# Kernel optimization log

Measured on AMD Instinct MI355X. Metric: run time of the kernel, lower is better.

Reference implementation:

```python
"""Hybrid bidirectional encoder trunk with parallel head groups (Hymba-style).

Two request groups share the same parameter arrays:
  x_prompt (BATCH, SEQ, D_MODEL), p_prompt (DEPTH, BATCH, SEQ, PLE_DIM) -> y_prompt (BATCH, SEQ, D_MODEL)
  x_sample (DEC_BATCH, DEC_SEQ, D_MODEL), p_sample (DEPTH, DEC_BATCH, DEC_SEQ, PLE_DIM) -> y_sample (DEC_BATCH, DEC_SEQ, D_MODEL)
Each layer: RMSNorm -> one combined input projection whose columns are partitioned among three mixers
(windowed GQA with per-head sink and shared T5 relative bias; short gated convolution; bidirectional RG-LRU),
each branch multiplied by its own SiLU gate path, concatenated -> one output projection -> residual add;
then a sigmoid-gated per-layer input embedding is added to the residual. Final RMSNorm.
"""
import math
import jax, jax.numpy as jnp
from jax import lax
import numpy as np

D_MODEL = 2048
BATCH = 2
SEQ = 8192
DEPTH = 2
DEC_BATCH = 8
DEC_SEQ = 2048

N_HEADS = 8
N_KV_HEADS = 2
HEAD_DIM = 128
Q_GROUP = N_HEADS // N_KV_HEADS
ATTN_WIDTH = N_HEADS * HEAD_DIM
KV_WIDTH = N_KV_HEADS * HEAD_DIM
WINDOW = 128
BLOCK = 128
N_BUCKETS = 32
MAX_DISTANCE = 128
CONV_WIDTH = D_MODEL // 4
CONV_K = 3
LRU_WIDTH = D_MODEL // 4
LRU_HEADS = 4
LRU_BLOCK = LRU_WIDTH // LRU_HEADS
LRU_CONV_K = 4
LRU_C = 8.0
MIX_WIDTH = ATTN_WIDTH + CONV_WIDTH + LRU_WIDTH
IN_SPLITS = (ATTN_WIDTH, KV_WIDTH, KV_WIDTH, ATTN_WIDTH,
             CONV_WIDTH, CONV_WIDTH, CONV_WIDTH, CONV_WIDTH,
             LRU_WIDTH, LRU_WIDTH)
IN_WIDTH = sum(IN_SPLITS)
PLE_DIM = 256
NORM_EPS = 1e-6
NEG_INF = -1e30


def _rmsnorm(x, g):
    x32 = x.astype(jnp.float32)
    y = x32 * lax.rsqrt(jnp.mean(x32 * x32, axis=-1, keepdims=True) + NORM_EPS)
    return (y * g.astype(jnp.float32)).astype(x.dtype)


def _t5_bucket(rel):
    half = N_BUCKETS // 2
    max_exact = half // 2
    ret = jnp.where(rel > 0, half, 0).astype(jnp.int32)
    n = jnp.abs(rel)
    nf = jnp.maximum(n, 1).astype(jnp.float32)
    large = max_exact + (jnp.log(nf / max_exact) / math.log(MAX_DISTANCE / max_exact)
                         * (half - max_exact)).astype(jnp.int32)
    large = jnp.minimum(large, half - 1)
    return ret + jnp.where(n < max_exact, n, large)


def _depthwise_conv(x, w, pad):
    c = x.shape[-1]
    return lax.conv_general_dilated(
        x, w[:, None, :].astype(x.dtype), window_strides=(1,), padding=[pad],
        dimension_numbers=('NWC', 'WIO', 'NWC'), feature_group_count=c)


def _windowed_gqa(q, k, v, rel_table, sink):
    b, s = q.shape[0], q.shape[1]
    nb = s // BLOCK
    qb = q.reshape(b, nb, BLOCK, N_KV_HEADS, Q_GROUP, HEAD_DIM)

    def band(t):
        tp = jnp.pad(t, ((0, 0), (BLOCK, BLOCK), (0, 0)))
        tp = tp.reshape(b, nb + 2, BLOCK, N_KV_HEADS, HEAD_DIM)
        return jnp.concatenate([tp[:, :-2], tp[:, 1:-1], tp[:, 2:]], axis=2)

    kb, vb = band(k), band(v)
    scores = jnp.einsum('bnqkgd,bnckd->bnkgqc', qb, kb).astype(jnp.float32) * (HEAD_DIM ** -0.5)
    q_off = jnp.arange(BLOCK, dtype=jnp.int32)[:, None]
    c_off = jnp.arange(3 * BLOCK, dtype=jnp.int32)[None, :]
    rel = c_off - BLOCK - q_off
    bias = rel_table.astype(jnp.float32)[_t5_bucket(rel)]
    bias = jnp.transpose(bias, (2, 0, 1)).reshape(N_KV_HEADS, Q_GROUP, BLOCK, 3 * BLOCK)
    key_pos = jnp.arange(nb, dtype=jnp.int32)[:, None] * BLOCK - BLOCK + c_off
    valid = (jnp.abs(rel) <= WINDOW)[None] & ((key_pos >= 0) & (key_pos < s))[:, None, :]
    scores = jnp.where(valid[None, :, None, None], scores + bias, NEG_INF)
    sink32 = sink.astype(jnp.float32).reshape(N_KV_HEADS, Q_GROUP, 1, 1)
    m = jnp.maximum(jnp.max(scores, axis=-1, keepdims=True), sink32)
    e = jnp.exp(scores - m)
    den = jnp.sum(e, axis=-1, keepdims=True) + jnp.exp(sink32 - m)
    probs = (e / den).astype(v.dtype)
    out = jnp.einsum('bnkgqc,bnckd->bnqkgd', probs, vb)
    return out.reshape(b, s, ATTN_WIDTH)


def _lin_combine(left, right):
    a_l, b_l = left
    a_r, b_r = right
    return a_l * a_r, a_r * b_l + b_r


def _rglru_direction(x, conv_w, conv_b, w_a, b_a, w_i, b_i, lam, pad, reverse):
    b, s = x.shape[0], x.shape[1]
    xc = _depthwise_conv(x, conv_w, pad) + conv_b.astype(x.dtype)
    xh = xc.reshape(b, s, LRU_HEADS, LRU_BLOCK)
    r = jax.nn.sigmoid(jnp.einsum('bshi,hij->bshj', xh, w_a).reshape(b, s, LRU_WIDTH).astype(jnp.float32)
                       + b_a.astype(jnp.float32))
    i = jax.nn.sigmoid(jnp.einsum('bshi,hij->bshj', xh, w_i).reshape(b, s, LRU_WIDTH).astype(jnp.float32)
                       + b_i.astype(jnp.float32))
    log_a = -LRU_C * r * jax.nn.softplus(-lam.astype(jnp.float32))
    a = jnp.exp(log_a)
    u = jnp.sqrt(-jnp.expm1(2.0 * log_a)) * (i * xc.astype(jnp.float32))
    _, hs = lax.associative_scan(_lin_combine, (a, u), reverse=reverse, axis=1)
    return hs


def _layer(h, p, norm_g, w_in, w_out, rel_table, sink, conv_w, lru_conv_w, lru_conv_b,
           lru_w_a, lru_b_a, lru_w_i, lru_b_i, lru_L, ple_norm, ple_w_gate, ple_w_proj):
    u = _rmsnorm(h, norm_g)
    z = jnp.einsum('bsd,de->bse', u, w_in)
    idx = np.cumsum(IN_SPLITS)[:-1].tolist()
    q, k, v, g_attn, c_b, c_c, c_x, g_conv, x_lru, g_lru = jnp.split(z, idx, axis=-1)
    y_attn = _windowed_gqa(q, k, v, rel_table, sink) * jax.nn.silu(g_attn)
    y_conv = c_b * _depthwise_conv(c_c * c_x, conv_w, (1, 1)) * jax.nn.silu(g_conv)
    y_fwd = _rglru_direction(x_lru, lru_conv_w[0], lru_conv_b[0], lru_w_a[0], lru_b_a[0],
                             lru_w_i[0], lru_b_i[0], lru_L[0], (LRU_CONV_K - 1, 0), False)
    y_bwd = _rglru_direction(x_lru, lru_conv_w[1], lru_conv_b[1], lru_w_a[1], lru_b_a[1],
                             lru_w_i[1], lru_b_i[1], lru_L[1], (0, LRU_CONV_K - 1), True)
    y_lru = (y_fwd + y_bwd).astype(h.dtype) * jax.nn.silu(g_lru)
    mix = jnp.concatenate([y_attn, y_conv, y_lru], axis=-1)
    h = h + jnp.einsum('bse,ed->bsd', mix, w_out)
    gate = jax.nn.sigmoid(jnp.einsum('bsd,de->bse', _rmsnorm(h, ple_norm), ple_w_gate))
    return h + gate * jnp.einsum('bsp,pd->bsd', p, ple_w_proj)


def _trunk(x, p, norm_mix, w_in, w_out, rel_bias, attn_sink, conv_w, lru_conv_w, lru_conv_b,
           lru_w_a, lru_b_a, lru_w_i, lru_b_i, lru_L, ple_norm, ple_w_gate, ple_w_proj, final_norm):
    h = x
    for l in range(DEPTH):
        h = _layer(h, p[l], norm_mix[l], w_in[l], w_out[l], rel_bias, attn_sink[l], conv_w[l],
                   lru_conv_w[l], lru_conv_b[l], lru_w_a[l], lru_b_a[l], lru_w_i[l], lru_b_i[l],
                   lru_L[l], ple_norm[l], ple_w_gate[l], ple_w_proj[l])
    return _rmsnorm(h, final_norm)


def setup_inputs(seed: int = 0) -> dict:
    key = jax.random.key(seed)
    ks = jax.random.split(key, 24)
    f32 = jnp.float32

    def nrm(k, shape, scale):
        return scale * jax.random.normal(k, shape, f32)

    a0 = jax.random.uniform(ks[16], (DEPTH, 2, LRU_WIDTH), f32, 0.9, 0.999)
    s0 = a0 ** (1.0 / LRU_C)
    lru_L = jnp.log(s0) - jnp.log1p(-s0)
    return {
        'x_prompt': nrm(ks[0], (BATCH, SEQ, D_MODEL), 1.0),
        'x_sample': nrm(ks[1], (DEC_BATCH, DEC_SEQ, D_MODEL), 1.0),
        'p_prompt': nrm(ks[2], (DEPTH, BATCH, SEQ, PLE_DIM), 1.0),
        'p_sample': nrm(ks[3], (DEPTH, DEC_BATCH, DEC_SEQ, PLE_DIM), 1.0),
        'norm_mix': 1.0 + nrm(ks[4], (DEPTH, D_MODEL), 0.02),
        'w_in': nrm(ks[5], (DEPTH, D_MODEL, IN_WIDTH), D_MODEL ** -0.5),
        'w_out': nrm(ks[6], (DEPTH, MIX_WIDTH, D_MODEL), MIX_WIDTH ** -0.5),
        'rel_bias': nrm(ks[7], (N_BUCKETS, N_HEADS), 0.5),
        'attn_sink': nrm(ks[8], (DEPTH, N_HEADS), 0.5),
        'conv_w': nrm(ks[9], (DEPTH, CONV_K, CONV_WIDTH), CONV_K ** -0.5),
        'lru_conv_w': nrm(ks[10], (DEPTH, 2, LRU_CONV_K, LRU_WIDTH), LRU_CONV_K ** -0.5),
        'lru_conv_b': nrm(ks[11], (DEPTH, 2, LRU_WIDTH), 0.02),
        'lru_w_a': nrm(ks[12], (DEPTH, 2, LRU_HEADS, LRU_BLOCK, LRU_BLOCK), LRU_BLOCK ** -0.5),
        'lru_b_a': nrm(ks[13], (DEPTH, 2, LRU_WIDTH), 0.1),
        'lru_w_i': nrm(ks[14], (DEPTH, 2, LRU_HEADS, LRU_BLOCK, LRU_BLOCK), LRU_BLOCK ** -0.5),
        'lru_b_i': nrm(ks[15], (DEPTH, 2, LRU_WIDTH), 0.1),
        'lru_L': lru_L,
        'ple_norm': 1.0 + nrm(ks[17], (DEPTH, D_MODEL), 0.02),
        'ple_w_gate': nrm(ks[18], (DEPTH, D_MODEL, D_MODEL), D_MODEL ** -0.5),
        'ple_w_proj': nrm(ks[19], (DEPTH, PLE_DIM, D_MODEL), PLE_DIM ** -0.5),
        'final_norm': 1.0 + nrm(ks[20], (D_MODEL,), 0.02),
    }


def reference(x_prompt, x_sample, p_prompt, p_sample, norm_mix, w_in, w_out, rel_bias, attn_sink,
              conv_w, lru_conv_w, lru_conv_b, lru_w_a, lru_b_a, lru_w_i, lru_b_i, lru_L,
              ple_norm, ple_w_gate, ple_w_proj, final_norm):
    y_prompt = _trunk(x_prompt, p_prompt, norm_mix, w_in, w_out, rel_bias, attn_sink, conv_w,
                      lru_conv_w, lru_conv_b, lru_w_a, lru_b_a, lru_w_i, lru_b_i, lru_L,
                      ple_norm, ple_w_gate, ple_w_proj, final_norm)
    y_sample = _trunk(x_sample, p_sample, norm_mix, w_in, w_out, rel_bias, attn_sink, conv_w,
                      lru_conv_w, lru_conv_b, lru_w_a, lru_b_a, lru_w_i, lru_b_i, lru_L,
                      ple_norm, ple_w_gate, ple_w_proj, final_norm)
    return (y_prompt, y_sample)
```

## Files before the change

kernel.hip:

```cpp
#include <hip/hip_runtime.h>
#include <hip/hip_cooperative_groups.h>
#include <cstdio>
#include <cstdint>
namespace cg = cooperative_groups;
namespace pg8 {
#define PG8_LAS __attribute__((address_space(3)))
typedef unsigned short bf16_t;
typedef short bf16x8 __attribute__((ext_vector_type(8)));
typedef float f32x4 __attribute__((ext_vector_type(4)));
typedef unsigned u32x4 __attribute__((ext_vector_type(4)));
constexpr int BM = 256, BK = 64, HALF = 128, HTB = HALF * BK * 2  , STAGE_BYTES = 8 * HTB, NXCD = 8, WGM = 8;

__host__ __device__ __forceinline__ int lds_byte(int r, int c) { const int st = (r >> 4) * 2 + (c >> 5), rr = r & 15, cc = c & 31, ob = rr * 64 + cc * 2; return st * 1024 + (ob ^ (((ob >> 9) & 1) << 5)); }
__host__ __device__ __forceinline__ void stage_rc(int b, int& R, int& C) { const int st = b / 1024, sb = b % 1024, swz = sb ^ (((sb >> 9) & 1) << 5); R = (st >> 1) * 16 + swz / 64; C = (st & 1) * 32 + (swz % 64) / 2; }
__host__ __device__ __forceinline__ int perm32(int rho) { const int n = rho >> 4, i = rho & 15; return 8 * (i >> 2) + 4 * n + (i & 3); }

struct Unit { int pm, pn; };
struct Gemm { const bf16_t* A; const bf16_t* Bt; int M, N, K; };

struct StaticOrder {
    int nM, nN, nwg, G, c;
    __host__ __device__ void init(int M, int N, int G_, int c_) { nM = M / BM; nN = N / BM; nwg = nM * nN; G = G_; c = c_; }
    __host__ __device__ bool next(int i, Unit& u) const {
        const long L = (long)i * G + c; if (L >= nwg) return false;
// ... 139 lines not shown
        for (int t = 0; t < nt; t += 2) {
            const bool last = (t == nt - 2);
            const char* a1 = cA + (size_t)(t + 1) * kstep;
            const char* a2 = last ? nA : cA + (size_t)(t + 2) * kstep; const char* b2 = last ? nB : cB + (size_t)(t + 2) * kstep;
            const char* a3 = a2 + kstep; const char* b3 = b2 + kstep;
            if (last && has_next) S.a_ready(nxt);
            if constexpr (SP2) {
            PG8_LDB(B0, 0, 0); PG8_LDB(B1, 0, 1); PG8_SCHED; PG8_LDA(At, 0, 0); PG8_STAGE(PG8_SA(1, 1), a1 + hstep, voffA);
            PG8_WAIT_V(8); PG8_WAIT_L(0); PG8_BAR; PG8_MMA(0, 0, At, B0); PG8_MMA(0, 1, At, B1); PG8_BAR; PG8_SCHED;
            PG8_LDA(At, 0, 1); PG8_STAGE(PG8_SB(0, 0), b2, voffB); PG8_STAGE(PG8_SB(0, 1), b2 + hstep, voffB); PG8_STAGE(PG8_SA(0, 0), a2, voffA);
            PG8_WAIT_V(8); PG8_WAIT_L(0); PG8_BAR; PG8_MMA(1, 0, At, B0); PG8_MMA(1, 1, At, B1); PG8_BAR; PG8_SCHED;
            PG8_LDB(B0, 1, 0); PG8_LDB(B1, 1, 1); PG8_SCHED; PG8_LDA(At, 1, 0); PG8_STAGE(PG8_SA(0, 1), a2 + hstep, voffA);
            PG8_WAIT_V(8); PG8_WAIT_L(0); PG8_BAR; PG8_MMA(0, 0, At, B0); PG8_MMA(0, 1, At, B1); PG8_BAR; PG8_SCHED;
            PG8_LDA(At, 1, 1); PG8_STAGE(PG8_SB(1, 0), b3, voffB); PG8_STAGE(PG8_SB(1, 1), b3 + hstep, voffB); PG8_STAGE(PG8_SA(1, 0), a3, voffA);
            PG8_WAIT_V(8); PG8_WAIT_L(0); PG8_BAR; PG8_MMA(1, 0, At, B0); PG8_MMA(1, 1, At, B1); PG8_BAR; PG8_SCHED;
            } else {
            PG8_LDB(B0, 0, 0); PG8_SCHED; PG8_LDA(At, 0, 0); PG8_STAGE(PG8_SA(1, 1), a1 + hstep, voffA);
            PG8_WAIT_L(8); PG8_BAR; PG8_WAIT_L(0); PG8_MMA(0, 0, At, B0); PG8_BAR; PG8_SCHED;
            PG8_LDB(B1, 0, 1); PG8_STAGE(PG8_SB(0, 0), b2, voffB);
            PG8_BAR; PG8_WAIT_L(0); PG8_MMA(0, 1, At, B1); PG8_BAR;
            PG8_LDA(At, 0, 1); PG8_STAGE(PG8_SA(0, 0), a2, voffA);
            PG8_BAR; PG8_WAIT_L(0); PG8_MMA(1, 0, At, B0); PG8_BAR; PG8_SCHED;
            PG8_STAGE(PG8_SB(0, 1), b2 + hstep, voffB);
            PG8_WAIT_V(6); PG8_BAR; PG8_MMA(1, 1, At, B1); PG8_BAR;
            PG8_LDB(B0, 1, 0); PG8_SCHED; PG8_LDA(At, 1, 0); PG8_STAGE(PG8_SA(0, 1), a2 + hstep, voffA);
            PG8_WAIT_L(8); PG8_BAR; PG8_WAIT_L(0); PG8_MMA(0, 0, At, B0); PG8_BAR; PG8_SCHED;
            PG8_LDB(B1, 1, 1); PG8_STAGE(PG8_SB(1, 0), b3, voffB);
            PG8_BAR; PG8_WAIT_L(0); PG8_MMA(0, 1, At, B1); PG8_BAR;
            PG8_LDA(At, 1, 1); PG8_STAGE(PG8_SA(1, 0), a3, voffA);
            PG8_BAR; PG8_WAIT_L(0); PG8_MMA(1, 0, At, B0); PG8_BAR; PG8_SCHED;
            PG8_STAGE(PG8_SB(1, 1), b3 + hstep, voffB);
            PG8_WAIT_V(6); PG8_BAR; PG8_MMA(1, 1, At, B1); PG8_BAR;
            }
        }
        if constexpr (ALIGN_EPI) { if (wr == 0) PG8_BAR; }
        if constexpr (!Epi::AFTER_DRAIN) { E(acc, cur, wr, wc, fr, fq); S.done(cur); }
        if (!has_next) break;
#pragma unroll
        for (int a = 0; a < 2; ++a)
#pragma unroll
            for (int b = 0; b < 2; ++b)
#pragma unroll
                for (int m = 0; m < 4; ++m)
#pragma unroll
                    for (int n = 0; n < 2; ++n) acc[a][b][m][n] = (f32x4){0.f, 0.f, 0.f, 0.f};
        cur = nxt; cA = nA; cB = nB; ++ui;
        if constexpr (ALIGN_EPI) { if (wr == 1) PG8_BAR; }
    }
    PG8_WAIT_V(0);
    if constexpr (!ALIGN_EPI) { if (wr == 0) PG8_BAR; }
    PG8_BAR;
    if constexpr (Epi::AFTER_DRAIN) { E.fused(acc, cur, wr, wc, fr, fq, lds, wid, lane); S.done(cur); }
#undef PG8_SA
#undef PG8_SB
#undef PG8_STAGE
#undef PG8_LDA
#undef PG8_LDB
#undef PG8_MMA
#undef PG8_WAIT_V
#undef PG8_WAIT_L
#undef PG8_BAR
#undef PG8_SCHED
}
}
#define LAS __attribute__((address_space(3)))
typedef unsigned short bf16;
typedef unsigned v4u __attribute__((ext_vector_type(4)));
typedef unsigned v2u __attribute__((ext_vector_type(2)));
typedef float v2f __attribute__((ext_vector_type(2)));
typedef float f32x4 __attribute__((ext_vector_type(4)));
typedef float f32x16 __attribute__((ext_vector_type(16)));
typedef short bf16x8 __attribute__((ext_vector_type(8)));
typedef short s16x4 __attribute__((ext_vector_type(4)));
constexpr int MTOK = 32768, DMOD = 2048, NZ = 5632, PLE = 256, NCHUNK = MTOK / 128;
constexpr int ZQ = 0, ZK = 1024, ZV = 1280, ZGA = 1536, ZCB = 2560, ZCC = 3072, ZCX = 3584, ZGC = 4096, ZXL = 4608, ZGL = 5120;
constexpr float LOG2E = 1.4426950408889634f;
constexpr int NWAVES = 8, NTHR = 512;
constexpr int LDS_BYTES = 147456;
constexpr size_t MiB = 1u << 20;
constexpr size_t WS_SSQ = 0;
constexpr size_t WS_AGG = 1 * MiB;
constexpr size_t WS_WL = 3 * MiB;
constexpr size_t WS_WPROJ = 4 * MiB;
constexpr size_t WS_WIN = 8 * MiB;
constexpr size_t WS_WOUT = 52 * MiB;
constexpr size_t WS_WGATE = 68 * MiB;
constexpr size_t WS_PB = 84 * MiB;
constexpr size_t WS_HBA = 116 * MiB;
constexpr size_t WS_HBB = 244 * MiB;
constexpr size_t WS_MIX = 372 * MiB;
constexpr size_t WS_PP = 500 * MiB;
constexpr size_t WS_Z = 628 * MiB;
constexpr size_t WS_END = 980 * MiB;

struct Params {
    const float *x_prompt, *x_sample, *p_prompt, *p_sample, *norm_mix, *w_in, *w_out, *rel_bias, *attn_sink, *conv_w, *lru_conv_w, *lru_conv_b,
                *lru_w_a, *lru_b_a, *lru_w_i, *lru_b_i, *lru_L, *ple_norm, *ple_w_gate, *ple_w_proj, *final_norm;
    float* out; unsigned char* ws;
};

__device__ __forceinline__ unsigned f2bf(float f) { unsigned u = __builtin_bit_cast(unsigned, f); return (u + 0x7fffu + ((u >> 16) & 1u)) >> 16; }
__device__ __forceinline__ unsigned pk2(float lo, float hi) { unsigned r; asm("v_cvt_pk_bf16_f32 %0, %1, %2" : "=v"(r) : "v"(lo), "v"(hi)); return r; }
__device__ __forceinline__ float bflo(unsigned w) { return __builtin_bit_cast(float, w << 16); }
__device__ __forceinline__ float bfhi(unsigned w) { return __builtin_bit_cast(float, w & 0xffff0000u); }
__device__ __forceinline__ float bf1(bf16 v) { return __builtin_bit_cast(float, (unsigned)v << 16); }
__device__ __forceinline__ float sigm(float x) { return __builtin_amdgcn_rcpf(1.f + __expf(-x)); }
__device__ __forceinline__ float silu(float x) { return x * sigm(x); }
__device__ __forceinline__ float wave_sum(float v) {
#pragma unroll
    for (int o = 1; o < 64; o <<= 1) v += __shfl_xor(v, o);
    return v;
}
__device__ __forceinline__ void seq_of_chunk(int c, int& s0, int& ns) { if (c < 128) { s0 = c & ~63; ns = 64; } else { s0 = c & ~15; ns = 16; } }

__device__ __forceinline__ void transpose_item(const float* W, int K, int N, bf16* WT, const float* kscale, LAS float* scr, int item, int lane) {
    const int nblk = N / 32, kb = item / nblk, nb = item % nblk, k0 = 64 * kb, n0 = 32 * nb;
#pragma unroll 8
    for (int i = 0; i < 32; ++i) { const int kk = 2 * i + (lane >> 5); float v = W[(size_t)(k0 + kk) * N + n0 + (lane & 31)]; if (kscale) v *= kscale[k0 + kk]; scr[kk * 33 + (lane & 31)] = v; }
    asm volatile("s_waitcnt lgkmcnt(0)" ::: "memory");
    const int c = lane & 7;
#pragma unroll
    for (int j = 0; j < 4; ++j) { const int n = (lane >> 3) + 8 * j; const LAS float* s = scr + (8 * c) * 33 + n;
        v4u o; o.x = pk2(s[0 * 33], s[1 * 33]); o.y = pk2(s[2 * 33], s[3 * 33]); o.z = pk2(s[4 * 33], s[5 * 33]); o.w = pk2(s[6 * 33], s[7 * 33]);
        *(v4u*)(WT + (size_t)(n0 + n) * K + k0 + 8 * c) = o; }
    asm volatile("s_waitcnt lgkmcnt(0)" ::: "memory");
}

__device__ __forceinline__ void p0_prologue(const Params& P, LAS unsigned char* lds, int tid, int G) {
    asm volatile("" : "+v"(tid));
    const int lane = tid & 63, wave = tid >> 6;
    const int gw = blockIdx.x * NWAVES + wave, NGW = G * NWAVES;
    const long gt = (long)blockIdx.x * NTHR + tid, NGT = (long)G * NTHR;
    unsigned char* ws = P.ws;
    { float* ssq = (float*)(ws + WS_SSQ); for (long i = gt; i < 4L * MTOK; i += NGT) ssq[MTOK + i] = 0.f; }
    LAS float* scr = (LAS float*)(lds + wave * 16384);
    constexpr int I_IN = (DMOD / 64) * (NZ / 32), I_SQ = (DMOD / 64) * (DMOD / 32), I_PR = (PLE / 64) * (DMOD / 32), I_L1 = (128 / 64) * (128 / 32), I_L = 16 * I_L1;
    constexpr int I_LAYER = I_IN + 2 * I_SQ + I_PR + I_L;
    for (int it = gw; it < 2 * I_LAYER; it += NGW) {
        const int l = it / I_LAYER; int r = it % I_LAYER;
        if (r < I_IN) { transpose_item(P.w_in + (size_t)l * DMOD * NZ, DMOD, NZ, (bf16*)(ws + WS_WIN) + (size_t)l * NZ * DMOD, P.norm_mix + l * DMOD, scr, r, lane); continue; } r -= I_IN;
        if (r < I_SQ) { transpose_item(P.w_out + (size_t)l * DMOD * DMOD, DMOD, DMOD, (bf16*)(ws + WS_WOUT) + (size_t)l * DMOD * DMOD, nullptr, scr, r, lane); continue; } r -= I_SQ;
        if (r < I_SQ) { transpose_item(P.ple_w_gate + (size_t)l * DMOD * DMOD, DMOD, DMOD, (bf16*)(ws + WS_WGATE) + (size_t)l * DMOD * DMOD, P.ple_norm + l * DMOD, scr, r, lane); continue; } r -= I_SQ;
        if (r < I_PR) { transpose_item(P.ple_w_proj + (size_t)l * PLE * DMOD, PLE, DMOD, (bf16*)(ws + WS_WPROJ) + (size_t)l * DMOD * PLE, nullptr, scr, r, lane); continue; } r -= I_PR;
        { const int mat = r / I_L1, sub = r % I_L1;
          const int dir = mat >> 3, which = (mat >> 2) & 1, h = mat & 3;
          const float* src = (which ? P.lru_w_i : P.lru_w_a) + ((size_t)((l * 2 + dir) * 4 + h)) * 128 * 128;
          bf16* dst = (bf16*)(ws + WS_WL) + ((size_t)(((l * 2 + dir) * 2 + which) * 4 + h)) * 128 * 128;
          transpose_item(src, 128, 128, dst, nullptr, scr, sub, lane); }
    }
    { bf16* hbA = (bf16*)(ws + WS_HBA); float* ssq = (float*)(ws + WS_SSQ);
      for (int row = gw; row < MTOK; row += NGW) {
          const float* xr = (row < 16384 ? P.x_prompt + (size_t)row * DMOD : P.x_sample + (size_t)(row - 16384) * DMOD);
          float s = 0.f;
#pragma unroll
          for (int j = 0; j < 8; ++j) { const f32x4 v = *(const f32x4*)(xr + 4 * lane + 256 * j); s += v[0] * v[0] + v[1] * v[1] + v[2] * v[2] + v[3] * v[3];
              v2u o; o.x = pk2(v[0], v[1]); o.y = pk2(v[2], v[3]); *(v2u*)(hbA + (size_t)row * DMOD + 4 * lane + 256 * j) = o; }
          s = wave_sum(s); if (lane == 0) ssq[row] = s; } }
    { bf16* pb = (bf16*)(ws + WS_PB);
      for (long i = gt; i < 2L * MTOK * PLE / 4; i += NGT) { const long e = i * 4; const int l = (int)(e / ((long)MTOK * PLE)); const long r = e % ((long)MTOK * PLE);
          const float* src = (r < 16384L * PLE) ? P.p_prompt + (size_t)l * 16384 * PLE + r : P.p_sample + (size_t)l * 16384 * PLE + (r - 16384L * PLE);
          const f32x4 v = *(const f32x4*)src; v2u o; o.x = pk2(v[0], v[1]); o.y = pk2(v[2], v[3]); *(v2u*)(pb + e) = o; } }
}

__device__ __forceinline__ int t5_bucket(int rel) {
    const int n = rel < 0 ? -rel : rel;
    int b = n < 8 ? n : 8 + (n >= 12) + (n >= 16) + (n >= 23) + (n >= 32) + (n >= 46) + (n >= 64) + (n >= 91);
// ... 161 lines not shown
        for (int mt = 0; mt < 8; ++mt) { ar[mt] = (f32x4){0.f, 0.f, 0.f, 0.f}; ai[mt] = (f32x4){0.f, 0.f, 0.f, 0.f}; }
        { const bf16* wa = LP.WL + ((size_t)((dir * 2 + 0) * 4 + hh)) * 16384 + (size_t)chl * 128 + 8 * q;
          const bf16* wi = LP.WL + ((size_t)((dir * 2 + 1) * 4 + hh)) * 16384 + (size_t)chl * 128 + 8 * q;
#pragma unroll
          for (int ks = 0; ks < 4; ++ks) { const bf16x8 bA = *(const bf16x8*)(wa + 32 * ks), bI = *(const bf16x8*)(wi + 32 * ks);
#pragma unroll
              for (int mt = 0; mt < 8; ++mt) { const bf16x8 af = *(const LAS bf16x8*)(lds + LR_XC + (16 * mt + (lane & 15)) * LR_XCP + (32 * ks + 8 * q) * 2);
                  ar[mt] = __builtin_amdgcn_mfma_f32_16x16x32_bf16(af, bA, ar[mt], 0, 0, 0);
                  ai[mt] = __builtin_amdgcn_mfma_f32_16x16x32_bf16(af, bI, ai[mt], 0, 0, 0); } } }
        const float b_a = LP.ba[dir * 512 + chg], b_i = LP.bi[dir * 512 + chg];
        const float c8 = 8.f * LOG2E * log1pf(__expf(-LP.L[dir * 512 + chg]));
        float Hrun = 0.f, Arun = 1.f;
#pragma unroll
        for (int mt = 0; mt < 8; ++mt) {
            float a[4], u[4];
#pragma unroll
            for (int r = 0; r < 4; ++r) { const int s = 16 * mt + 4 * q + r;
                const float er = __builtin_amdgcn_exp2f(-LOG2E * (ar[mt][r] + b_a)), ei = __builtin_amdgcn_exp2f(-LOG2E * (ai[mt][r] + b_i));
                const float dr = 1.f + er, di = 1.f + ei, R = __builtin_amdgcn_rcpf(dr * di);
                const float rr = R * di, ii = R * dr;
                const float av = __builtin_amdgcn_exp2f(-c8 * rr);
                const float xcv = bf1(*(const LAS bf16*)(lds + LR_XC + s * LR_XCP + chl * 2));
                a[r] = av; u[r] = __builtin_amdgcn_sqrtf(fmaxf(1.f - av * av, 0.f)) * ii * xcv; }
            float A4 = a[0] * a[1] * a[2] * a[3];
            float B4 = ((u[0] * a[1] + u[1]) * a[2] + u[2]) * a[3] + u[3];
            { const float Ap = __shfl_up(A4, 16), Bp = __shfl_up(B4, 16); if (q >= 1) { B4 = A4 * Bp + B4; A4 = A4 * Ap; } }
            { const float Ap = __shfl_up(A4, 32), Bp = __shfl_up(B4, 32); if (q >= 2) { B4 = A4 * Bp + B4; A4 = A4 * Ap; } }
            float Ae = __shfl_up(A4, 16), Be = __shfl_up(B4, 16); if (q == 0) { Ae = 1.f; Be = 0.f; }
            const float At = __shfl(A4, 48 + (lane & 15)), Bt = __shfl(B4, 48 + (lane & 15));
            float hcur = Ae * Hrun + Be, pcur = Arun * Ae;
#pragma unroll
            for (int r = 0; r < 4; ++r) { hcur = a[r] * hcur + u[r]; pcur *= a[r]; const int s = 16 * mt + 4 * q + r; const int t = dir ? 127 - s : s;
                if (dir == 0) Y[t * LR_YP + chl] = hcur; else Y[t * LR_YP + chl] += hcur;
                *(LAS bf16*)(lds + LR_PB + t * LR_XCP + chl * 2) = (bf16)(pk2(pcur, 0.f) & 0xffffu); }
            Hrun = At * Hrun + Bt; Arun *= At;
        }
        if (q == 0) { float* ag = agg + (size_t)c * 2048 + (size_t)dir * 1024 + 2 * chg; ag[0] = Arun; ag[1] = Hrun; }
        __syncthreads();
        { bf16* dst = PFB + (size_t)dir * MTOK * 512;
          for (int p = tid; p < 128 * 16; p += NTHR) { const int t = p >> 4, pc = p & 15;
              *(v4u*)(dst + (size_t)(tb + t) * 512 + hh * 128 + pc * 8) = *(const LAS v4u*)(lds + LR_PB + t * LR_XCP + pc * 16); } }
    }
    for (int p = tid; p < 128 * 16; p += NTHR) { const int t = p >> 4, pc = p & 15; const LAS float* yr = Y + t * LR_YP + pc * 8;
        v4u ow; ow.x = pk2(yr[0], yr[1]); ow.y = pk2(yr[2], yr[3]); ow.z = pk2(yr[4], yr[5]); ow.w = pk2(yr[6], yr[7]);
        *(v4u*)(LL + (size_t)(tb + t) * 512 + hh * 128 + pc * 8) = ow; }
    __syncthreads();
}

__device__ __forceinline__ void lru_light(LAS unsigned char* lds, int c, const bf16* z, bf16* mix, const float* agg, const bf16* LL, const bf16* PFB, int tid) {
    asm volatile("" : "+v"(tid));
    int s0, ns; seq_of_chunk(c, s0, ns);
    LAS float* car = (LAS float*)lds;
    {
      const float* ag0 = agg + 2 * tid; const float* ag1 = agg + 1024 + 2 * tid;
      float H0 = 0.f, H1 = 0.f; int cc = s0, cd = s0 + ns - 1;
      for (; cc + 8 <= c; cc += 8) { v2f v[8];
#pragma unroll
          for (int k = 0; k < 8; ++k) v[k] = *(const v2f*)(ag0 + (size_t)(cc + k) * 2048);
#pragma unroll
          for (int k = 0; k < 8; ++k) H0 = v[k][0] * H0 + v[k][1]; }
      for (; cc < c; ++cc) { const v2f v = *(const v2f*)(ag0 + (size_t)cc * 2048); H0 = v[0] * H0 + v[1]; }
      for (; cd - 8 >= c; cd -= 8) { v2f v[8];
#pragma unroll
          for (int k = 0; k < 8; ++k) v[k] = *(const v2f*)(ag1 + (size_t)(cd - k) * 2048);
#pragma unroll
          for (int k = 0; k < 8; ++k) H1 = v[k][0] * H1 + v[k][1]; }
      for (; cd > c; --cd) { const v2f v = *(const v2f*)(ag1 + (size_t)cd * 2048); H1 = v[0] * H1 + v[1]; }
      car[tid] = H0; car[512 + tid] = H1; }
    __syncthreads();
    const int tb = c * 128;
    for (int p = tid; p < 128 * 64; p += NTHR) { const int t = p >> 6, c8 = (p & 63) * 8; const size_t ro = (size_t)(tb + t) * 512 + c8;
        const v4u lv = *(const v4u*)(LL + ro), fv = *(const v4u*)(PFB + ro), bv = *(const v4u*)(PFB + (size_t)MTOK * 512 + ro);
        const v4u gv = *(const v4u*)(z + (size_t)(tb + t) * NZ + ZGL + c8);
        float o[8];
#pragma unroll
        for (int e = 0; e < 4; ++e) {
            o[2 * e] = (bflo(lv[e]) + bflo(fv[e]) * car[c8 + 2 * e] + bflo(bv[e]) * car[512 + c8 + 2 * e]) * silu(bflo(gv[e]));
            o[2 * e + 1] = (bfhi(lv[e]) + bfhi(fv[e]) * car[c8 + 2 * e + 1] + bfhi(bv[e]) * car[512 + c8 + 2 * e + 1]) * silu(bfhi(gv[e])); }
        v4u ow; ow.x = pk2(o[0], o[1]); ow.y = pk2(o[2], o[3]); ow.z = pk2(o[4], o[5]); ow.w = pk2(o[6], o[7]);
        *(v4u*)(mix + (size_t)(tb + t) * DMOD + 1536 + c8) = ow; }
    __syncthreads();
}

#ifndef PH_LO
#define PH_LO 0
#endif
__global__ void __launch_bounds__(NTHR, 2) fwd_megakernel(Params P) {
    extern __shared__ __attribute__((aligned(16))) unsigned char lds_raw[];
    LAS unsigned char* lds = (LAS unsigned char*)lds_raw;
    cg::grid_group grid = cg::this_grid();
    const int tid = threadIdx.x, G = gridDim.x;
    unsigned char* ws = P.ws;
    float* ssq = (float*)(ws + WS_SSQ); float* agg = (float*)(ws + WS_AGG);
    bf16* hbA = (bf16*)(ws + WS_HBA); bf16* hbB = (bf16*)(ws + WS_HBB); bf16* mix = (bf16*)(ws + WS_MIX); bf16* pp = (bf16*)(ws + WS_PP); bf16* z = (bf16*)(ws + WS_Z);

#ifndef NO_P0
    p0_prologue(P, lds, tid, G);
#ifdef DUP_P0
    __syncthreads(); p0_prologue(P, lds, tid, G);
#endif
#endif
    grid.sync();
#pragma unroll 1
    for (int l = 0; l < 2; ++l) {
        { pg8::Gemm g{hbA, (const bf16*)(ws + WS_WIN) + (size_t)l * NZ * DMOD, MTOK, NZ, DMOD}; pg8::StaticOrder S; S.init(MTOK, NZ, G, (int)blockIdx.x);
          pg8::EpiZ E{z, NZ, ssq + (size_t)(2 * l) * MTOK};
          pg8::gemm_phase<pg8::EpiZ, pg8::StaticOrder, true, true>(lds, g, S, E);
#ifdef DUP_A
          pg8::gemm_phase<pg8::EpiZ, pg8::StaticOrder, true, true>(lds, g, S, E);
#endif
 }
        { pg8::Gemm g{(const bf16*)(ws + WS_PB) + (size_t)l * MTOK * PLE, (const bf16*)(ws + WS_WPROJ) + (size_t)l * DMOD * PLE, MTOK, DMOD, PLE}; pg8::StaticOrder S; S.init(MTOK, DMOD, G, (int)blockIdx.x);
          pg8::EpiZ E{pp, DMOD, nullptr};
#ifndef NO_GP
          pg8::gemm_phase<pg8::EpiZ, pg8::StaticOrder, true, true>(lds, g, S, E);
#endif
 }
        grid.sync();
#ifdef DUP_MIX
        for (int rep = 0; rep < 2; ++rep) {
#endif
        LruLayer LP{P.lru_conv_w + (size_t)l * 2 * 4 * 512, P.lru_conv_b + l * 1024, P.lru_b_a + l * 1024, P.lru_b_i + l * 1024, P.lru_L + l * 1024, (const bf16*)(ws + WS_WL) + (size_t)l * 16 * 16384};
        bf16* LL = hbB; bf16* PFB = hbB + (size_t)MTOK * 512;
        for (int it = blockIdx.x; it < NCHUNK * 4; it += G) lru_heavy(lds, it, z, LP, agg, LL, PFB, tid);
        grid.sync();
        attn_build_tab(lds, P.rel_bias, tid);
        __syncthreads();
#ifndef NO_ATTN
        for (int it = blockIdx.x; it < NCHUNK * 4; it += G) attn_item(lds, it, z, mix, P.attn_sink + l * 8, tid);
#ifdef DUP_ATTN
        for (int it = blockIdx.x; it < NCHUNK * 4; it += G) attn_item(lds, it, z, mix, P.attn_sink + l * 8, tid);
#endif
#endif
        for (int it = blockIdx.x; it < NCHUNK; it += G) lru_light(lds, it, z, mix, agg, LL, PFB, tid);
#ifndef NO_CONV
        conv_phase(z, mix, P.conv_w + (size_t)l * 3 * 512, G, tid);
#ifdef DUP_CONV
        conv_phase(z, mix, P.conv_w + (size_t)l * 3 * 512, G, tid);
#endif
#endif
        grid.sync();
#ifdef DUP_MIX
        }
#endif
        { pg8::Gemm g{mix, (const bf16*)(ws + WS_WOUT) + (size_t)l * DMOD * DMOD, MTOK, DMOD, DMOD}; pg8::StaticOrder S; S.init(MTOK, DMOD, G, (int)blockIdx.x);
          pg8::EpiRes E{hbA, hbB, ssq + (size_t)(2 * l + 1) * MTOK};
#ifndef NO_GC
          pg8::gemm_phase<pg8::EpiRes, pg8::StaticOrder, true, true>(lds, g, S, E);
#endif
 }
        grid.sync();
        { pg8::Gemm g{hbB, (const bf16*)(ws + WS_WGATE) + (size_t)l * DMOD * DMOD, MTOK, DMOD, DMOD}; pg8::StaticOrder S; S.init(MTOK, DMOD, G, (int)blockIdx.x);
          pg8::EpiGate E{ssq + (size_t)(2 * l + 1) * MTOK, hbB, pp, hbA, ssq + (size_t)(2 * l + 2) * MTOK};
#ifndef NO_GD
          pg8::gemm_phase<pg8::EpiGate, pg8::StaticOrder, true, true>(lds, g, S, E);
#endif
 }
        grid.sync();
    }
    { const int lane = tid & 63, gw = blockIdx.x * NWAVES + (tid >> 6), NGW = G * NWAVES; const float* sf = ssq + (size_t)4 * MTOK;
      for (int row = gw; row < MTOK; row += NGW) { const float rs = rsqrtf(sf[row] * (1.f / DMOD) + 1e-6f); float* orow = P.out + (size_t)row * DMOD; const bf16* hrow = hbA + (size_t)row * DMOD;
#pragma unroll
          for (int j = 0; j < 4; ++j) { const int cidx = 8 * lane + 512 * j; const v4u hv = *(const v4u*)(hrow + cidx); const f32x4 g0 = *(const f32x4*)(P.final_norm + cidx), g1 = *(const f32x4*)(P.final_norm + cidx + 4);
              f32x4 v0, v1; v0[0] = bflo(hv.x) * rs * g0[0]; v0[1] = bfhi(hv.x) * rs * g0[1]; v0[2] = bflo(hv.y) * rs * g0[2]; v0[3] = bfhi(hv.y) * rs * g0[3];
              v1[0] = bflo(hv.z) * rs * g1[0]; v1[1] = bfhi(hv.z) * rs * g1[1]; v1[2] = bflo(hv.w) * rs * g1[2]; v1[3] = bfhi(hv.w) * rs * g1[3];
              *(f32x4*)(orow + cidx) = v0; *(f32x4*)(orow + cidx + 4) = v1; } } }
}

extern "C" void kernel_launch(void* const* d_in, const int* in_sizes, int n_in, void* d_out, int out_size, void* d_ws, size_t ws_size, hipStream_t stream) {
    static int grid_blocks = 0;
    if (!grid_blocks) {
        if (n_in != 21 || ws_size < WS_END) { fprintf(stderr, "kernel_launch: unexpected n_in %d / ws_size %zu\n", n_in, ws_size); grid_blocks = -1; return; }
        int dev = 0, cus = 0, per_cu = 0;
        (void)hipGetDevice(&dev);
        (void)hipDeviceGetAttribute(&cus, hipDeviceAttributeMultiprocessorCount, dev);
        (void)hipFuncSetAttribute((const void*)fwd_megakernel, hipFuncAttributeMaxDynamicSharedMemorySize, LDS_BYTES);
        (void)hipOccupancyMaxActiveBlocksPerMultiprocessor(&per_cu, (const void*)fwd_megakernel, NTHR, LDS_BYTES);
        if (per_cu < 1) { fprintf(stderr, "kernel_launch: occupancy query says %d blocks/CU\n", per_cu); per_cu = 1; }
        grid_blocks = cus;
    }
    if (grid_blocks < 0) return;
    Params p{};
    const float** pf = (const float**)&p;
    for (int i = 0; i < 21; ++i) pf[i] = (const float*)d_in[i];
    p.out = (float*)d_out; p.ws = (unsigned char*)d_ws;
    void* args[] = {&p};
    hipError_t e = hipLaunchCooperativeKernel((void*)fwd_megakernel, dim3(grid_blocks), dim3(NTHR), args, LDS_BYTES, stream);
    if (e != hipSuccess) fprintf(stderr, "cooperative launch failed: %s (grid %d)\n", hipGetErrorString(e), grid_blocks);
}
```

Before: 3.734 ms.

## Replace cooperative grid.sync with hierarchical per-XCD atomic barrier

Replaces every grid-wide cooperative-groups sync in the megakernel with a custom two-level barrier. Blocks first arrive on a counter for their own XCD, then one leader per XCD arrives on a top-level counter, with spinning, sleeps and a timeout escape. The control words are zeroed with a memset before each launch. The goal is to cut the cost of cross-die atomic traffic at each of the roughly eleven grid barriers. In exchange it adds an extra memset launch, correctness risk in the generation counting and timeout paths, and unused DUP_* probe macros.

```diff
diff --git a/kernel.hip b/kernel.hip
--- a/kernel.hip
+++ b/kernel.hip
@@ -245,6 +245,7 @@
 constexpr size_t WS_AGG = 1 * MiB;
 constexpr size_t WS_WL = 3 * MiB;
 constexpr size_t WS_WPROJ = 4 * MiB;
+constexpr size_t WS_CTL = 6 * MiB, CTL_BYTES = 16384;
 constexpr size_t WS_WIN = 8 * MiB;
 constexpr size_t WS_WOUT = 52 * MiB;
 constexpr size_t WS_WGATE = 68 * MiB;
@@ -572,6 +573,74 @@
     __syncthreads();
 }
 
+#define XB_TMO      128
+#define XB_XCNT(j)  (256  + 64 * (j))
+#define XB_XSUB(j)  (1280 + 64 * (j))
+#define XB_XGEN(j)  (2304 + 64 * (j))
+#define XB_TOP      3328
+#define XB_TOPGEN   3392
+#define XCD_BAR_WORDS 3456
+#define XB_SPIN_CAP (1u << 18)
+
+__device__ __forceinline__ unsigned xb_ld(unsigned* p)              { return __hip_atomic_load(p, __ATOMIC_RELAXED, __HIP_MEMORY_SCOPE_AGENT); }
+__device__ __forceinline__ unsigned xb_add(unsigned* p, unsigned v) { return __hip_atomic_fetch_add(p, v, __ATOMIC_RELAXED, __HIP_MEMORY_SCOPE_AGENT); }
+__device__ __forceinline__ unsigned xb_xcc_id() { return (unsigned)__builtin_amdgcn_s_getreg((3 << 11) | 20) & 0xFu; }
+#define XB_SPIN(cond, bar) do { unsigned _sp = 0; while (cond) { __builtin_amdgcn_s_sleep(1); \
+    if ((++_sp & 255u) == 0u) { if (xb_ld(&(bar)[XB_TMO])) break; if (_sp > XB_SPIN_CAP) { atomicAdd(&(bar)[XB_TMO], 1u); break; } } } } while (0)
+
+struct XcdBarrier {
+    unsigned* bar; unsigned x;
+    volatile LAS unsigned* st;
+};
+
+__device__ __forceinline__ XcdBarrier xcd_barrier_post(unsigned* bar, volatile LAS unsigned* st) {
+    XcdBarrier b; b.bar = bar; b.x = xb_xcc_id(); b.st = st;
+    if (threadIdx.x == 0) (void)xb_add(&bar[XB_XCNT(b.x)], 1u);
+    return b;
+}
+__device__ __forceinline__ void xcd_barrier_complete(unsigned* bar, unsigned x, unsigned& nloc, unsigned& nx) {
+    const unsigned G = gridDim.x * gridDim.y * gridDim.z;
+    unsigned sum, cnt, mine, sp = 0u;
+    for (;;) {
+        sum = 0u; cnt = 0u; mine = 0u;
+#pragma unroll
+        for (unsigned j = 0; j < 16; ++j) { const unsigned c = xb_ld(&bar[XB_XCNT(j)]); sum += c; cnt += (c > 0u) ? 1u : 0u; mine = (j == x) ? c : mine; }
+        if (sum == G) break;
+        __builtin_amdgcn_s_sleep(1);
+        if ((++sp & 255u) == 0u) { if (xb_ld(&bar[XB_TMO])) break; if (sp > XB_SPIN_CAP) { atomicAdd(&bar[XB_TMO], 1u); break; } }
+    }
+    nloc = mine > 0u ? mine : 1u; nx = cnt > 0u ? cnt : 1u;
+}
+
+__device__ __forceinline__ void xcd_barrier(const XcdBarrier& b) {
+    asm volatile("s_waitcnt vmcnt(0)" ::: "memory");
+    __syncthreads();
+    if (threadIdx.x == 0) {
+        unsigned* bar = b.bar;
+        __builtin_amdgcn_s_waitcnt(0);
+        unsigned nloc = b.st[0], nx = b.st[1];
+        if (nloc == 0u) { xcd_barrier_complete(bar, b.x, nloc, nx); b.st[0] = nloc; b.st[1] = nx; }
+        const unsigned old = xb_add(&bar[XB_XSUB(b.x)], 1u);
+        const unsigned gen = old / nloc;
+        if (old + 1u == (gen + 1u) * nloc) {
+            __builtin_amdgcn_fence(__ATOMIC_RELEASE, "agent");
+            asm volatile("s_waitcnt vmcnt(0)" ::: "memory");
+            const unsigned og = xb_add(&bar[XB_TOP], 1u);
+            const unsigned tg = og / nx;
+            if (og + 1u == (tg + 1u) * nx) xb_add(&bar[XB_TOPGEN], 1u);
+            else XB_SPIN(xb_ld(&bar[XB_TOPGEN]) == tg, bar);
+            __builtin_amdgcn_fence(__ATOMIC_ACQUIRE, "agent");
+            xb_add(&bar[XB_XGEN(b.x)], 1u);
+            asm volatile("s_waitcnt vmcnt(0)" ::: "memory");
+        } else {
+            XB_SPIN(xb_ld(&bar[XB_XGEN(b.x)]) == gen, bar);
+            __builtin_amdgcn_fence(__ATOMIC_ACQUIRE, "agent");
+            asm volatile("s_waitcnt vmcnt(0)" ::: "memory");
+        }
+    }
+    __syncthreads();
+}
+
 #ifndef PH_LO
 #define PH_LO 0
 #endif
@@ -581,6 +650,10 @@
     cg::grid_group grid = cg::this_grid();
     const int tid = threadIdx.x, G = gridDim.x;
     unsigned char* ws = P.ws;
+    volatile LAS unsigned* MISC = (volatile LAS unsigned*)(lds + LDS_BYTES - 64);
+    if (tid < 16) MISC[tid] = 0u;
+    __syncthreads();
+    XcdBarrier xbar = xcd_barrier_post((unsigned*)(ws + WS_CTL), MISC);
     float* ssq = (float*)(ws + WS_SSQ); float* agg = (float*)(ws + WS_AGG);
     bf16* hbA = (bf16*)(ws + WS_HBA); bf16* hbB = (bf16*)(ws + WS_HBB); bf16* mix = (bf16*)(ws + WS_MIX); bf16* pp = (bf16*)(ws + WS_PP); bf16* z = (bf16*)(ws + WS_Z);
 
@@ -590,7 +663,12 @@
     __syncthreads(); p0_prologue(P, lds, tid, G);
 #endif
 #endif
-    grid.sync();
+    if (P.ws == nullptr) grid.sync();
+    xcd_barrier(xbar);
+#ifdef DUP_SYNC
+#pragma unroll 1
+    for (int r = 0; r < 10; ++r) xcd_barrier(xbar);
+#endif
 #pragma unroll 1
     for (int l = 0; l < 2; ++l) {
         { pg8::Gemm g{hbA, (const bf16*)(ws + WS_WIN) + (size_t)l * NZ * DMOD, MTOK, NZ, DMOD}; pg8::StaticOrder S; S.init(MTOK, NZ, G, (int)blockIdx.x);
@@ -606,14 +684,17 @@
           pg8::gemm_phase<pg8::EpiZ, pg8::StaticOrder, true, true>(lds, g, S, E);
 #endif
  }
-        grid.sync();
+        xcd_barrier(xbar);
 #ifdef DUP_MIX
         for (int rep = 0; rep < 2; ++rep) {
 #endif
         LruLayer LP{P.lru_conv_w + (size_t)l * 2 * 4 * 512, P.lru_conv_b + l * 1024, P.lru_b_a + l * 1024, P.lru_b_i + l * 1024, P.lru_L + l * 1024, (const bf16*)(ws + WS_WL) + (size_t)l * 16 * 16384};
         bf16* LL = hbB; bf16* PFB = hbB + (size_t)MTOK * 512;
         for (int it = blockIdx.x; it < NCHUNK * 4; it += G) lru_heavy(lds, it, z, LP, agg, LL, PFB, tid);
-        grid.sync();
+#ifdef DUP_HEAVY
+        for (int it = blockIdx.x; it < NCHUNK * 4; it += G) lru_heavy(lds, it, z, LP, agg, LL, PFB, tid);
+#endif
+        xcd_barrier(xbar);
         attn_build_tab(lds, P.rel_bias, tid);
         __syncthreads();
 #ifndef NO_ATTN
@@ -623,13 +704,16 @@
 #endif
 #endif
         for (int it = blockIdx.x; it < NCHUNK; it += G) lru_light(lds, it, z, mix, agg, LL, PFB, tid);
+#ifdef DUP_LIGHT
+        for (int it = blockIdx.x; it < NCHUNK; it += G) lru_light(lds, it, z, mix, agg, LL, PFB, tid);
+#endif
 #ifndef NO_CONV
         conv_phase(z, mix, P.conv_w + (size_t)l * 3 * 512, G, tid);
 #ifdef DUP_CONV
         conv_phase(z, mix, P.conv_w + (size_t)l * 3 * 512, G, tid);
 #endif
 #endif
-        grid.sync();
+        xcd_barrier(xbar);
 #ifdef DUP_MIX
         }
 #endif
@@ -639,14 +723,14 @@
           pg8::gemm_phase<pg8::EpiRes, pg8::StaticOrder, true, true>(lds, g, S, E);
 #endif
  }
-        grid.sync();
+        xcd_barrier(xbar);
         { pg8::Gemm g{hbB, (const bf16*)(ws + WS_WGATE) + (size_t)l * DMOD * DMOD, MTOK, DMOD, DMOD}; pg8::StaticOrder S; S.init(MTOK, DMOD, G, (int)blockIdx.x);
           pg8::EpiGate E{ssq + (size_t)(2 * l + 1) * MTOK, hbB, pp, hbA, ssq + (size_t)(2 * l + 2) * MTOK};
 #ifndef NO_GD
           pg8::gemm_phase<pg8::EpiGate, pg8::StaticOrder, true, true>(lds, g, S, E);
 #endif
  }
-        grid.sync();
+        xcd_barrier(xbar);
     }
     { const int lane = tid & 63, gw = blockIdx.x * NWAVES + (tid >> 6), NGW = G * NWAVES; const float* sf = ssq + (size_t)4 * MTOK;
       for (int row = gw; row < MTOK; row += NGW) { const float rs = rsqrtf(sf[row] * (1.f / DMOD) + 1e-6f); float* orow = P.out + (size_t)row * DMOD; const bf16* hrow = hbA + (size_t)row * DMOD;
@@ -670,6 +754,7 @@
         grid_blocks = cus;
     }
     if (grid_blocks < 0) return;
+    (void)hipMemsetAsync((unsigned char*)d_ws + WS_CTL, 0, CTL_BYTES, stream);
     Params p{};
     const float** pf = (const float**)&p;
     for (int i = 0; i < 21; ++i) pf[i] = (const float*)d_in[i];
```

New measurement: 3.527 ms. 1.06x faster.
